# Kernel optimization log

Hardware: AMD Instinct MI355X
Metric: run time of the kernel (lower is better)

## Reference

```python
import numpy as np
import jax, jax.numpy as jnp
from jax import lax

D_MODEL = 1024
BATCH = 2
SEQ = 8192
DEPTH = 2

GRID_W = 64
CTX_LEN = 256
M_HEADS = 4
M_DQK = 128
M_DV = 256
M_CHUNK = 64
M_QK = M_HEADS * M_DQK
M_V = M_HEADS * M_DV
M_GATES = 2 * 2 * M_HEADS
A_HEADS = 8
A_KV_HEADS = 2
A_GROUP = A_HEADS // A_KV_HEADS
A_HD = 128
A_Q = A_HEADS * A_HD
A_KV = A_KV_HEADS * A_HD
Q_BLOCK = 128
ROPE_THETA = 10000.0
C_WIDTH = D_MODEL
CONV_K = 3
D_FF = 4 * D_MODEL
N_MOD = 6
EPS = 1e-6
COL_SIZES = (M_QK, M_QK, M_V, M_V, M_GATES, A_Q, A_KV, A_KV, C_WIDTH, C_WIDTH, C_WIDTH, D_MODEL, D_MODEL, D_MODEL)
IN_COLS = sum(COL_SIZES)


def rms_norm(x, g):
    xf = x.astype(jnp.float32)
    y = xf * lax.rsqrt(jnp.mean(xf * xf, axis=-1, keepdims=True) + EPS)
    return (y * g).astype(x.dtype)


def modulate(x, shift, scale):
    return x * (1 + scale) + shift


def heads(t, n):
    return t.reshape(*t.shape[:-1], n, t.shape[-1] // n)


def split_columns(z):
    return jnp.split(z, np.cumsum(COL_SIZES)[:-1].tolist(), axis=-1)


def axial_rope_tables(n_tokens):
    rows = n_tokens // GRID_W
    row_idx = jnp.repeat(jnp.arange(rows), GRID_W)
    col_idx = jnp.tile(jnp.arange(GRID_W), rows)
    n_freq = A_HD // 4
    inv_freq = ROPE_THETA ** (-jnp.arange(n_freq, dtype=jnp.float32) / n_freq)
    pos = jnp.stack([row_idx, col_idx], axis=-1).astype(jnp.float32)
    ang = pos[:, :, None] * inv_freq
    return jnp.cos(ang), jnp.sin(ang)


def apply_rope(x, cos, sin):
    b, s, h, d = x.shape
    xr = x.astype(jnp.float32).reshape(b, s, h, 2, 2, d // 4)
    x1, x2 = xr[..., 0, :], xr[..., 1, :]
    cs = cos[None, :, None]
    sn = sin[None, :, None]
    out = jnp.stack([x1 * cs - x2 * sn, x1 * sn + x2 * cs], axis=-2)
    return out.reshape(b, s, h, d).astype(x.dtype)


def mlstm_scan(q, k, v, log_i, log_f, state):
    b, h, s, _ = q.shape
    dv = v.shape[-1]
    nc = s // M_CHUNK

    def chunks(t):
        return jnp.moveaxis(t.reshape(b, h, nc, M_CHUNK, *t.shape[3:]), 2, 0)

    tri = jnp.tril(jnp.ones((M_CHUNK, M_CHUNK), dtype=bool))

    def step(carry, inp):
        c_mat, n_vec, m = carry
        qc, kc, vc, ic, fc = inp
        bcum = jnp.cumsum(fc, axis=-1)
        d = jnp.where(tri, bcum[..., :, None] - bcum[..., None, :] + ic[..., None, :], -jnp.inf)
        inter = bcum + m[..., None]
        m_t = jnp.maximum(inter, jnp.max(d, axis=-1))
        w_intra = jnp.exp(d - m_t[..., None])
        w_inter = jnp.exp(inter - m_t)
        s_qk = jnp.einsum('bhtd,bhsd->bhts', qc, kc) * w_intra
        num = jnp.einsum('bhts,bhsv->bhtv', s_qk, vc) + w_inter[..., None] * jnp.einsum('bhtd,bhdv->bhtv', qc, c_mat)
        den = jnp.sum(s_qk, axis=-1) + w_inter * jnp.einsum('bhtd,bhd->bht', qc, n_vec)
        h_out = num / jnp.maximum(jnp.abs(den), jnp.exp(-m_t))[..., None]
        b_last = bcum[..., -1]
        g = b_last[..., None] - bcum + ic
        m_new = jnp.maximum(b_last + m, jnp.max(g, axis=-1))
        w_g = jnp.exp(g - m_new[..., None])
        w_c = jnp.exp(b_last + m - m_new)
        c_new = w_c[..., None, None] * c_mat + jnp.einsum('bhs,bhsd,bhsv->bhdv', w_g, kc, vc)
        n_new = w_c[..., None] * n_vec + jnp.einsum('bhs,bhsd->bhd', w_g, kc)
        return (c_new, n_new, m_new), h_out

    state, hs = lax.scan(step, state, (chunks(q), chunks(k), chunks(v), chunks(log_i), chunks(log_f)))
    return state, jnp.moveaxis(hs, 0, 2).reshape(b, h, s, dv)


def mlstm_inputs(parts, gate_b):
    mq, mk, mv, mg = parts[0], parts[1], parts[2], parts[4]
    bsz, n = mq.shape[:2]

    def hm(t):
        return jnp.swapaxes(heads(t, M_HEADS), 1, 2).astype(jnp.float32)

    gates = (mg.reshape(bsz, n, 2, 2, M_HEADS).astype(jnp.float32) + gate_b).transpose(0, 2, 3, 4, 1)
    return hm(mq) * (M_DQK ** -0.5), hm(mk), hm(mv), gates


def mlstm_bidirectional(q_l, k_l, v_l, g_l, q_c, k_c, v_c, g_c):
    bsz = q_l.shape[0]
    init = (jnp.zeros((bsz, M_HEADS, M_DQK, M_DV), jnp.float32),
            jnp.zeros((bsz, M_HEADS, M_DQK), jnp.float32),
            jnp.zeros((bsz, M_HEADS), jnp.float32))
    outs = []
    for direction in range(2):
        rev = (lambda t: jnp.flip(t, axis=2)) if direction == 1 else (lambda t: t)

        def run(q, k, v, g, state):
            return mlstm_scan(rev(q), rev(k), rev(v), rev(g[:, direction, 0]),
                              rev(jax.nn.log_sigmoid(g[:, direction, 1])), state)

        ctx_state, h_c = run(q_c, k_c, v_c, g_c, init)
        _, h_l = run(q_l, k_l, v_l, g_l, ctx_state)
        outs.append((rev(h_l), rev(h_c)))
    return outs[0][0] + outs[1][0], outs[0][1] + outs[1][1]


def mlstm_output(h, o_pre, gain):
    h = jnp.swapaxes(h, 1, 2)
    h = h * lax.rsqrt(jnp.mean(h * h, axis=-1, keepdims=True) + EPS)
    h = h.reshape(*h.shape[:2], M_V) * gain
    return (h * jax.nn.sigmoid(o_pre.astype(jnp.float32))).astype(o_pre.dtype)


def gqa_attend(q, k, v):
    s = jnp.einsum('bqhgd,bkhd->bhgqk', q, k).astype(jnp.float32) * (A_HD ** -0.5)
    p = jax.nn.softmax(s, axis=-1).astype(v.dtype)
    return jnp.einsum('bhgqk,bkhd->bqhgd', p, v)


def latent_attention(q, k_all, v_all):
    b, s = q.shape[:2]
    nb = s // Q_BLOCK
    qb = jnp.moveaxis(q.reshape(b, nb, Q_BLOCK, A_KV_HEADS, A_GROUP, A_HD), 1, 0)
    out = lax.map(lambda blk: gqa_attend(blk, k_all, v_all), qb)
    return jnp.moveaxis(out, 0, 1).reshape(b, s, A_Q)


def context_attention(q, k, v):
    b, n = q.shape[:2]
    return gqa_attend(q.reshape(b, n, A_KV_HEADS, A_GROUP, A_HD), k, v).reshape(b, n, A_Q)


def attn_q(parts, q_g):
    return rms_norm(heads(parts[5], A_HEADS), q_g)


def attn_kv(parts, k_g):
    return rms_norm(heads(parts[6], A_KV_HEADS), k_g), heads(parts[7], A_KV_HEADS)


def short_conv(u, w):
    up = jnp.pad(u, ((0, 0), (1, 1), (0, 0)))
    return w[0] * up[:, :-2] + w[1] * up[:, 1:-1] + w[2] * up[:, 2:]


def conv_branch(parts, w):
    u, gate_b, gate_c = parts[8], parts[9], parts[10]
    return gate_b * short_conv(gate_c * u, w)


def merge_branches(y_m, y_a, y_c, parts, w_pm, w_pa, w_pc, w_o):
    ga, gb, gc = parts[11], parts[12], parts[13]
    merged = (jax.nn.sigmoid(ga) * (y_m @ w_pm) + jax.nn.sigmoid(gb) * (y_a @ w_pa)
              + jax.nn.sigmoid(gc) * (y_c @ w_pc))
    return merged @ w_o


def squared_relu_mlp(h, w_up, w_down):
    return jnp.square(jax.nn.relu(h @ w_up)) @ w_down


def setup_inputs(seed: int = 0) -> dict:
    key = jax.random.key(seed)
    ks = jax.random.split(key, 24)
    nrm = jax.random.normal
    f32 = jnp.float32
    ib = 0.1 * nrm(ks[8], (DEPTH, 2, 1, M_HEADS), f32)
    fb = 3.0 + jnp.linspace(0.0, 3.0, M_HEADS, dtype=f32)[None, None, None, :] + 0.1 * nrm(ks[9], (DEPTH, 2, 1, M_HEADS), f32)
    return {
        'x': nrm(ks[0], (BATCH, SEQ, D_MODEL), f32),
        'c': nrm(ks[1], (BATCH, D_MODEL), f32),
        'ctx': nrm(ks[2], (BATCH, CTX_LEN, D_MODEL), f32),
        'c_ctx': nrm(ks[3], (D_MODEL,), f32),
        'w_ada': nrm(ks[4], (DEPTH, D_MODEL, N_MOD * D_MODEL), f32) * (0.5 * D_MODEL ** -0.5),
        'b_ada': 0.02 * nrm(ks[5], (DEPTH, N_MOD * D_MODEL), f32),
        'norm1': 1.0 + 0.05 * nrm(ks[6], (DEPTH, D_MODEL), f32),
        'norm2': 1.0 + 0.05 * nrm(ks[7], (DEPTH, D_MODEL), f32),
        'w_in': nrm(ks[10], (DEPTH, D_MODEL, IN_COLS), f32) * D_MODEL ** -0.5,
        'mlstm_gate_b': jnp.concatenate([ib, fb], axis=2),
        'mlstm_norm': 1.0 + 0.05 * nrm(ks[11], (DEPTH, M_V), f32),
        'q_norm': 1.0 + 0.05 * nrm(ks[12], (DEPTH, A_HD), f32),
        'k_norm': 1.0 + 0.05 * nrm(ks[13], (DEPTH, A_HD), f32),
        'conv_w': nrm(ks[14], (DEPTH, CONV_K, C_WIDTH), f32) * CONV_K ** -0.5,
        'w_proj_m': nrm(ks[15], (DEPTH, M_V, D_MODEL), f32) * M_V ** -0.5,
        'w_proj_a': nrm(ks[16], (DEPTH, A_Q, D_MODEL), f32) * A_Q ** -0.5,
        'w_proj_c': nrm(ks[17], (DEPTH, C_WIDTH, D_MODEL), f32) * C_WIDTH ** -0.5,
        'w_out': nrm(ks[18], (DEPTH, D_MODEL, D_MODEL), f32) * D_MODEL ** -0.5,
        'w_up': nrm(ks[19], (DEPTH, D_MODEL, D_FF), f32) * D_MODEL ** -0.5,
        'w_down': nrm(ks[20], (DEPTH, D_FF, D_MODEL), f32) * D_FF ** -0.5,
        'final_norm': 1.0 + 0.05 * nrm(ks[21], (D_MODEL,), f32),
    }


def reference(x, c, ctx, c_ctx, w_ada, b_ada, norm1, norm2, w_in, mlstm_gate_b, mlstm_norm, q_norm, k_norm,
              conv_w, w_proj_m, w_proj_a, w_proj_c, w_out, w_up, w_down, final_norm):
    cos, sin = axial_rope_tables(x.shape[1])
    for layer in range(DEPTH):
        need_ctx = layer < DEPTH - 1
        mod_l = jax.nn.silu(c) @ w_ada[layer] + b_ada[layer]
        mod_c = jax.nn.silu(c_ctx) @ w_ada[layer] + b_ada[layer]
        sh1, sc1, g1, sh2, sc2, g2 = jnp.split(mod_l[:, None, :], N_MOD, axis=-1)
        csh1, csc1, cg1, csh2, csc2, cg2 = jnp.split(mod_c, N_MOD, axis=-1)

        p_l = split_columns(modulate(rms_norm(x, norm1[layer]), sh1, sc1) @ w_in[layer])
        p_c = split_columns(modulate(rms_norm(ctx, norm1[layer]), csh1, csc1) @ w_in[layer])

        mq_l, mk_l, mv_l, mg_l = mlstm_inputs(p_l, mlstm_gate_b[layer])
        mq_c, mk_c, mv_c, mg_c = mlstm_inputs(p_c, mlstm_gate_b[layer])
        hm_l, hm_c = mlstm_bidirectional(mq_l, mk_l, mv_l, mg_l, mq_c, mk_c, mv_c, mg_c)
        ym_l = mlstm_output(hm_l, p_l[3], mlstm_norm[layer])

        aq_l = apply_rope(attn_q(p_l, q_norm[layer]), cos, sin)
        ak_l, av_l = attn_kv(p_l, k_norm[layer])
        ak_l = apply_rope(ak_l, cos, sin)
        ak_c, av_c = attn_kv(p_c, k_norm[layer])
        ya_l = latent_attention(aq_l, jnp.concatenate([ak_c, ak_l], axis=1), jnp.concatenate([av_c, av_l], axis=1))

        yc_l = conv_branch(p_l, conv_w[layer])

        x = x + g1 * merge_branches(ym_l, ya_l, yc_l, p_l, w_proj_m[layer], w_proj_a[layer], w_proj_c[layer], w_out[layer])
        x = x + g2 * squared_relu_mlp(modulate(rms_norm(x, norm2[layer]), sh2, sc2), w_up[layer], w_down[layer])

        if need_ctx:
            ym_c = mlstm_output(hm_c, p_c[3], mlstm_norm[layer])
            ya_c = context_attention(attn_q(p_c, q_norm[layer]), ak_c, av_c)
            yc_c = conv_branch(p_c, conv_w[layer])
            ctx = ctx + cg1 * merge_branches(ym_c, ya_c, yc_c, p_c, w_proj_m[layer], w_proj_a[layer], w_proj_c[layer], w_out[layer])
            ctx = ctx + cg2 * squared_relu_mlp(modulate(rms_norm(ctx, norm2[layer]), csh2, csc2), w_up[layer], w_down[layer])
    return rms_norm(x, final_norm)
```

## Files before the change

kernel.hip:

```cpp
#include <hip/hip_runtime.h>
#include <hip/hip_cooperative_groups.h>
#include <cstdio>
#include <cstdint>
namespace cg = cooperative_groups;

#ifndef MULTI_LAUNCH
#define MULTI_LAUNCH 0
#endif

typedef unsigned short bf16_t;
typedef short s16x8 __attribute__((ext_vector_type(8)));
typedef short s16x4 __attribute__((ext_vector_type(4)));
typedef float f32x4 __attribute__((ext_vector_type(4)));
typedef float f32x2 __attribute__((ext_vector_type(2)));
typedef unsigned u32x4 __attribute__((ext_vector_type(4)));
typedef unsigned u32x2 __attribute__((ext_vector_type(2)));

constexpr int D = 1024, TR = 16896, PB = 8448, NCTX = 256, SEQ = 8192, INC = 10768, DFF = 4096;
constexpr int NMT = TR / 128;
constexpr float EPS = 1e-6f;
constexpr float QSCALE = 0.08838834764831845f * 1.4426950408889634f;
constexpr float MQSCALE = 0.08838834764831845f;

constexpr size_t E1 = (size_t)TR * 1024 * 2;
constexpr size_t OFF_CNT = 0;
constexpr size_t OFF_ROPE = 4096;
constexpr size_t OFF_MOD = OFF_ROPE + 128 * 32 * 8;
constexpr size_t OFF_GATES = OFF_MOD + 2 * 3 * 6144 * 4;
constexpr size_t OFF_CTXB = OFF_GATES + (size_t)TR * 16 * 4;
constexpr size_t OFF_W = OFF_CTXB + (size_t)512 * 1024 * 4;
constexpr size_t W_IN = 0, W_PM = W_IN + (size_t)10752 * 1024 * 2, W_PA = W_PM + 2097152, W_PC = W_PA + 2097152, W_O = W_PC + 2097152,
                 W_UP = W_O + 2097152, W_DN = W_UP + 8388608, W_END = W_DN + 8388608;
constexpr size_t OFF_S = OFF_W + W_END;
constexpr size_t OFF_PO = OFF_S + 8 * E1;
constexpr size_t OFF_ML = OFF_PO + (size_t)2 * 256 * 128 * 128 * 2;
constexpr size_t OFF_GW = OFF_ML + (size_t)2 * 256 * 128 * 8;
constexpr size_t WS_NEED = OFF_GW + (size_t)2 * 16 * 1024 * 4;

struct Params {
  const float *x, *c, *ctx, *c_ctx, *w_ada, *b_ada, *norm1, *norm2, *w_in, *gate_b, *mnorm, *qn, *kn, *conv_w, *wpm, *wpa, *wpc, *wout, *wup, *wdn, *fnorm;
  float* out; char* ws;
};

__device__ __forceinline__ int otid() { int t = threadIdx.x; asm volatile("" : "+v"(t)); return t; }
__device__ __forceinline__ float shx(float x, int m, int lane) { return __builtin_bit_cast(float, __builtin_amdgcn_ds_bpermute((lane ^ m) << 2, __builtin_bit_cast(int, x))); }
__device__ __forceinline__ float shl_(float x, int src) { return __builtin_bit_cast(float, __builtin_amdgcn_ds_bpermute(src << 2, __builtin_bit_cast(int, x))); }
__device__ __forceinline__ bf16_t* slot(const Params& P, int s) { return (bf16_t*)(P.ws + OFF_S + (size_t)s * E1); }
__device__ __forceinline__ bf16_t* wbuf(const Params& P, size_t off) { return (bf16_t*)(P.ws + OFF_W + off); }

__device__ __forceinline__ unsigned pk2(float lo, float hi) { unsigned r; asm("v_cvt_pk_bf16_f32 %0, %1, %2" : "=v"(r) : "v"(lo), "v"(hi)); return r; }
__device__ __forceinline__ bf16_t f2bf(float f) { return (bf16_t)(pk2(f, f) & 0xffffu); }
__device__ __forceinline__ float bflo(unsigned u) { return __uint_as_float(u << 16); }
__device__ __forceinline__ float bfhi(unsigned u) { return __uint_as_float(u & 0xffff0000u); }
__device__ __forceinline__ float sigmoidf_(float x) { return 1.f / (1.f + __expf(-x)); }

__device__ __forceinline__ const float* xsrc_row(const Params& P, bool useInput, int R) {
  const int b = R / PB, p = R - b * PB;
  if (p < NCTX) return (useInput ? P.ctx : (const float*)(P.ws + OFF_CTXB)) + (size_t)(b * NCTX + p) * D;
  return (useInput ? P.x : (const float*)P.out) + (size_t)(b * SEQ + p - NCTX) * D;
}
__device__ __forceinline__ float* xdst_row(const Params& P, int R) {
  const int b = R / PB, p = R - b * PB;
  if (p < NCTX) return (float*)(P.ws + OFF_CTXB) + (size_t)(b * NCTX + p) * D;
  return P.out + (size_t)(b * SEQ + p - NCTX) * D;
}
__device__ __forceinline__ const float* modrow(const Params& P, int layer, int R0) {
  const int b = R0 / PB, p = R0 - b * PB;
  const int mi = (p < NCTX) ? 2 : b;
  return (const float*)(P.ws + OFF_MOD) + (size_t)(layer * 3 + mi) * 6144;
}

constexpr int LDT = 72;
constexpr int LDG = 40;
typedef float f32x16 __attribute__((ext_vector_type(16)));
template <int MW, int NT>
__device__ __forceinline__ void gemm_core(const bf16_t* __restrict__ A, int lda, const bf16_t* __restrict__ Bt, int ldb, int K, f32x16 (&acc)[MW / 2][NT / 2], bf16_t* sm) {
  const int tid = otid(), lane = tid & 63, w = tid >> 6, r = lane & 31, h = lane >> 5;
  const int ldr = tid >> 3, ldk = (tid & 7) * 8;
  constexpr int NA = 2 * MW, NB = NT / 2, LDK = 72;
  u32x4 ra[NA], rb[NB];
  const bf16_t* ap = A + (size_t)ldr * lda + ldk;
  const bf16_t* bp = Bt + (size_t)ldr * ldb + ldk;
  bf16_t* As = sm; bf16_t* Bs = sm + 64 * MW * LDK;
  const int nk = K >> 6;
  auto gload = [&](int kt) {
#pragma unroll
    for (int i = 0; i < NA; ++i) ra[i] = *(const u32x4*)(ap + (size_t)(32 * i) * lda + kt * 64);
#pragma unroll
    for (int i = 0; i < NB; ++i) rb[i] = *(const u32x4*)(bp + (size_t)(32 * i) * ldb + kt * 64);
  };
  gload(0);
  for (int kt = 0; kt < nk; ++kt) {
    __syncthreads();
#pragma unroll
    for (int i = 0; i < NA; ++i) *(u32x4*)(As + (ldr + 32 * i) * LDK + ldk) = ra[i];
#pragma unroll
    for (int i = 0; i < NB; ++i) *(u32x4*)(Bs + (ldr + 32 * i) * LDK + ldk) = rb[i];
    __syncthreads();
    gload(min(kt + 1, nk - 1));
    __builtin_amdgcn_s_setprio(1);
#pragma unroll
    for (int ks = 0; ks < 4; ++ks) {
      s16x8 af[MW / 2], bfr[NT / 2];
#pragma unroll
      for (int m = 0; m < MW / 2; ++m) af[m] = *(const s16x8*)(As + (16 * MW * w + 32 * m + r) * LDK + 16 * ks + 8 * h);
#pragma unroll
      for (int n = 0; n < NT / 2; ++n) bfr[n] = *(const s16x8*)(Bs + (32 * n + r) * LDK + 16 * ks + 8 * h);
#pragma unroll
      for (int m = 0; m < MW / 2; ++m)
#pragma unroll
        for (int n = 0; n < NT / 2; ++n) acc[m][n] = __builtin_amdgcn_mfma_f32_32x32x16_bf16(af[m], bfr[n], acc[m][n], 0, 0, 0);
    }
    __builtin_amdgcn_s_setprio(0);
  }
  __syncthreads();
}

template <int MW, int NT>
__device__ __forceinline__ void zero_acc(f32x16 (&acc)[MW / 2][NT / 2]) {
#pragma unroll
  for (int m = 0; m < MW / 2; ++m)
#pragma unroll
    for (int n = 0; n < NT / 2; ++n)
#pragma unroll
      for (int e = 0; e < 16; ++e) acc[m][n][e] = 0.f;
}
__device__ __forceinline__ int big_R0(int bt) { return (bt >> 5) * PB + NCTX + (bt & 31) * 256; }
__device__ __forceinline__ int small_R0(int st) { return (st >> 1) * PB + (st & 1) * 128; }

__device__ __forceinline__ int winmap(int n) {
  if (n < 3072) return n;
  if (n < 4608) return n + 16;
  if (n < 5632) return 5648 + (n - 4608);
  if (n < 7680) { const int j = (n - 5632) >> 7, c = (n - 5632) & 127; return c < 64 ? 4624 + 64 * j + c : 6672 + 64 * j + (c - 64); }
  return 7696 + (n - 7680);
}
__device__ void convert_tile(const float* __restrict__ src, int lds, int srccol0, bf16_t* __restrict__ dst, int K, int kt, int n0, float* tl) {
  const int tid = otid();
  __syncthreads();
#pragma unroll
  for (int i = 0; i < 4; ++i) {
    const int k = i * 16 + (tid >> 4), n4 = (tid & 15) * 4;
    const f32x4 v = *(const f32x4*)(src + (size_t)(kt * 64 + k) * lds + srccol0 + n4);
    tl[k * 65 + n4] = v[0]; tl[k * 65 + n4 + 1] = v[1]; tl[k * 65 + n4 + 2] = v[2]; tl[k * 65 + n4 + 3] = v[3];
  }
  __syncthreads();
  const int n = tid >> 2, ks = (tid & 3) * 16;
  u32x4 o0, o1;
  o0.x = pk2(tl[(ks + 0) * 65 + n], tl[(ks + 1) * 65 + n]); o0.y = pk2(tl[(ks + 2) * 65 + n], tl[(ks + 3) * 65 + n]);
  o0.z = pk2(tl[(ks + 4) * 65 + n], tl[(ks + 5) * 65 + n]); o0.w = pk2(tl[(ks + 6) * 65 + n], tl[(ks + 7) * 65 + n]);
  o1.x = pk2(tl[(ks + 8) * 65 + n], tl[(ks + 9) * 65 + n]); o1.y = pk2(tl[(ks + 10) * 65 + n], tl[(ks + 11) * 65 + n]);
  o1.z = pk2(tl[(ks + 12) * 65 + n], tl[(ks + 13) * 65 + n]); o1.w = pk2(tl[(ks + 14) * 65 + n], tl[(ks + 15) * 65 + n]);
  bf16_t* d = dst + (size_t)(n0 + n) * K + kt * 64 + ks;
  *(u32x4*)d = o0; *(u32x4*)(d + 8) = o1;
}
constexpr int CONV_A_ITEMS = 2688 + 4 * 256, CONV_B_ITEMS = 2048;
__device__ void convert_item(const Params& P, int layer, int set, int item, float* tl) {
  if (set == 0) {
    if (item < 2688) { const int nt = item % 168, kt = item / 168; convert_tile(P.w_in + (size_t)layer * 1024 * INC, INC, winmap(nt * 64), wbuf(P, W_IN), 1024, kt, nt * 64, tl); return; }
    item -= 2688; const int j = item >> 8, t = item & 255, nt = t & 15, kt = t >> 4;
    const float* src = (j == 0 ? P.wpm : j == 1 ? P.wpa : j == 2 ? P.wpc : P.wout) + (size_t)layer * 1024 * 1024;
    convert_tile(src, 1024, nt * 64, wbuf(P, W_PM + (size_t)j * 2097152), 1024, kt, nt * 64, tl);
  } else {
    if (item < 1024) { const int nt = item & 63, kt = item >> 6; convert_tile(P.wup + (size_t)layer * 1024 * 4096, 4096, nt * 64, wbuf(P, W_UP), 1024, kt, nt * 64, tl); }
    else { item -= 1024; const int nt = item & 15, kt = item >> 4; convert_tile(P.wdn + (size_t)layer * 4096 * 1024, 1024, nt * 64, wbuf(P, W_DN), 4096, kt, nt * 64, tl); }
  }
}

__device__ void mod_item(const Params& P, int item, float* sv) {
  const int tid = otid(), l = item / 96, j0 = (item % 96) * 64;
  __syncthreads();
  for (int idx = tid; idx < 3072; idx += 256) { const int mi = idx >> 10, k = idx & 1023; const float v = mi < 2 ? P.c[mi * 1024 + k] : P.c_ctx[k]; sv[idx] = v / (1.f + __expf(-v)); }
  __syncthreads();
  const int cl = tid & 15, kg = tid >> 4;
  f32x4 a0 = {0.f, 0.f, 0.f, 0.f}, a1 = a0, a2 = a0;
  const float* wp = P.w_ada + ((size_t)l * 1024 + kg * 64) * 6144 + j0 + 4 * cl;
#pragma unroll 8
  for (int k = 0; k < 64; ++k) {
    const f32x4 wv = *(const f32x4*)(wp + (size_t)k * 6144);
    a0 += wv * sv[kg * 64 + k]; a1 += wv * sv[1024 + kg * 64 + k]; a2 += wv * sv[2048 + kg * 64 + k];
  }
  float* red = sv + 3072;
  *(f32x4*)(red + (kg * 3 + 0) * 64 + 4 * cl) = a0; *(f32x4*)(red + (kg * 3 + 1) * 64 + 4 * cl) = a1; *(f32x4*)(red + (kg * 3 + 2) * 64 + 4 * cl) = a2;
  __syncthreads();
  if (tid < 192) { const int m = tid >> 6, jl = tid & 63; float sacc = P.b_ada[l * 6144 + j0 + jl];
#pragma unroll
    for (int q = 0; q < 16; ++q) sacc += red[(q * 3 + m) * 64 + jl];
    ((float*)(P.ws + OFF_MOD))[(size_t)(l * 3 + m) * 6144 + j0 + jl] = sacc; }
}
__device__ void rope_item(const Params& P) {
  const int tid = otid();
  f32x2* rt = (f32x2*)(P.ws + OFF_ROPE);
  for (int e = tid; e < 4096; e += 256) {
    const int pos = e >> 5, f = e & 31;
    double inv = 1.0; for (int q = 0; q < f; ++q) inv *= 0.7498942093324559;
    const float invf = (float)inv; const float angf = (float)pos * invf;
    const double x = (double)angf;
    const double n = rint(x / 6.283185307179586), r = x - n * 6.283185307179586, r2 = r * r;
    double ts = 1.0, tc = 1.0, ss = 1.0, sc = 1.0;
    for (int k = 1; k <= 14; ++k) { tc *= -r2 / (double)((2 * k - 1) * (2 * k)); sc += tc; ts *= -r2 / (double)((2 * k) * (2 * k + 1)); ss += ts; }
    rt[e] = (f32x2){(float)sc, (float)(r * ss)};
  }
}
__device__ void phase_prologue(const Params& P, char* sm) {
  for (int i = blockIdx.x * 256 + otid(); i < 512 * 1024 / 4; i += gridDim.x * 256) ((f32x4*)(P.ws + OFF_CTXB))[i] = ((const f32x4*)P.ctx)[i];
  const int NI = 192 + 1 + 2 + CONV_A_ITEMS + CONV_B_ITEMS;
  for (int it = blockIdx.x; it < NI; it += gridDim.x) {
    if (it < 192) mod_item(P, it, (float*)sm);
    else if (it == 192) rope_item(P);
    else if (it < 195) {
      const int l = it - 193;
      const float* wi = P.w_in + (size_t)l * 1024 * INC + 3072; float* gw = (float*)(P.ws + OFF_GW) + l * 16384;
      for (int idx = otid(); idx < 16384; idx += 256) { const int k = idx >> 4, j = idx & 15; gw[j * 1024 + k] = wi[(size_t)k * INC + j]; }
    }
    else if (it < 195 + CONV_A_ITEMS) convert_item(P, 0, 0, it - 195, (float*)sm);
    else convert_item(P, 0, 1, it - 195 - CONV_A_ITEMS, (float*)sm);
  }
}

__device__ void phase_norm(const Params& P, int layer, int which, char* smc) {
  float* wgt = (float*)smc;
  const int tid = otid(), lane = tid & 63, w = tid >> 6;
  if (which == 0) {
    const f32x4* gw = (const f32x4*)(P.ws + OFF_GW) + layer * 4096;
#pragma unroll
    for (int i = 0; i < 16; ++i) ((f32x4*)wgt)[tid + 256 * i] = gw[tid + 256 * i];
    __syncthreads();
  }
  const float* gvec = (which == 0 ? P.norm1 : P.norm2) + layer * 1024;
  bf16_t* hout = slot(P, 0);
  auto loadrow = [&](int R, f32x4 (&xv)[4]) {
    const float* xr = (which == 0) ? xsrc_row(P, layer == 0, R) : (const float*)xdst_row(P, R);
#pragma unroll
    for (int i = 0; i < 4; ++i) xv[i] = *(const f32x4*)(xr + 256 * i + lane * 4);
  };
  const int rstride = gridDim.x * 4;
  f32x4 xn[4];
  int R = blockIdx.x * 4 + w;
  if (R < TR) loadrow(R, xn);
  for (; R < TR; R += rstride) {
    f32x4 xv[4];
#pragma unroll
    for (int i = 0; i < 4; ++i) xv[i] = xn[i];
    if (R + rstride < TR) loadrow(R + rstride, xn);
    const int b = R / PB, p = R - b * PB;
    if (layer == 1 && which == 1 && p < NCTX) continue;
    const float* mod = (const float*)(P.ws + OFF_MOD) + (size_t)(layer * 3 + (p < NCTX ? 2 : b)) * 6144 + (which == 0 ? 0 : 3072);
    f32x4 gv4[4], sh4[4], sc4[4];
#pragma unroll
    for (int i = 0; i < 4; ++i) { const int col = 256 * i + lane * 4; gv4[i] = *(const f32x4*)(gvec + col); sh4[i] = *(const f32x4*)(mod + col); sc4[i] = *(const f32x4*)(mod + 1024 + col); }
    float ss = 0.f;
#pragma unroll
    for (int i = 0; i < 4; ++i) ss += xv[i][0] * xv[i][0] + xv[i][1] * xv[i][1] + xv[i][2] * xv[i][2] + xv[i][3] * xv[i][3];
#pragma unroll
    for (int o = 32; o >= 1; o >>= 1) ss += shx(ss, o, lane);
    const float rstd = rsqrtf(ss * (1.f / 1024.f) + EPS);
#pragma unroll
    for (int i = 0; i < 4; ++i) {
#pragma unroll
      for (int e = 0; e < 4; ++e) xv[i][e] = (xv[i][e] * rstd * gv4[i][e]) * (1.f + sc4[i][e]) + sh4[i][e];
    }
#pragma unroll
    for (int i = 0; i < 4; ++i) {
      u32x2 o; o.x = pk2(xv[i][0], xv[i][1]); o.y = pk2(xv[i][2], xv[i][3]);
      *(u32x2*)(hout + (size_t)R * 1024 + 256 * i + lane * 4) = o;
    }
    if (which == 0) {
      float sj[16];
#pragma unroll
      for (int j = 0; j < 16; ++j) {
        float sacc = 0.f;
#pragma unroll
        for (int i = 0; i < 4; ++i) { const f32x4 wv = *(const f32x4*)(wgt + j * 1024 + 256 * i + lane * 4); sacc += xv[i][0] * wv[0] + xv[i][1] * wv[1] + xv[i][2] * wv[2] + xv[i][3] * wv[3]; }
        sj[j] = sacc;
      }
      const bool b5 = lane & 32, b4 = lane & 16, b3 = lane & 8, b2 = lane & 4;
      float a8[8], a4[4], a2[2];
#pragma unroll
      for (int j = 0; j < 8; ++j) { const float keep = b5 ? sj[8 + j] : sj[j], send = b5 ? sj[j] : sj[8 + j]; a8[j] = keep + shx(send, 32, lane); }
#pragma unroll
      for (int j = 0; j < 4; ++j) { const float keep = b4 ? a8[4 + j] : a8[j], send = b4 ? a8[j] : a8[4 + j]; a4[j] = keep + shx(send, 16, lane); }
#pragma unroll
      for (int j = 0; j < 2; ++j) { const float keep = b3 ? a4[2 + j] : a4[j], send = b3 ? a4[j] : a4[2 + j]; a2[j] = keep + shx(send, 8, lane); }
      float e = (b2 ? a2[1] : a2[0]) + shx(b2 ? a2[0] : a2[1], 4, lane);
      e += shx(e, 1, lane); e += shx(e, 2, lane);
      if ((lane & 3) == 0) ((float*)(P.ws + OFF_GATES))[(size_t)R * 16 + (lane >> 2)] = e + P.gate_b[layer * 16 + (lane >> 2)];
    }
  }
  if (which == 1 && layer == 0) { for (int it = blockIdx.x; it < CONV_A_ITEMS; it += gridDim.x) convert_item(P, 1, 0, it, (float*)smc); }
  if (which == 0 && layer == 1) { for (int it = blockIdx.x; it < CONV_B_ITEMS; it += gridDim.x) convert_item(P, 1, 1, it, (float*)smc); }
}

__device__ __forceinline__ bool gemm_unit(int i, int NTN, bool withCtx, bool& isBig, int& R0, int& nt) {
  const int x = blockIdx.x & 7, loc = blockIdx.x >> 3, nloc = gridDim.x >> 3;
  int j = loc + i * nloc;
  if (j < 8 * NTN) {
    const int jl = j & 63;
    isBig = true; nt = (j >> 6) * 8 + ((jl & 1) | ((jl >> 4) << 1)); R0 = big_R0(8 * x + ((jl >> 1) & 7)); return true;
  }
  j -= 8 * NTN;
  if (!withCtx) return false;
  const int sidx = x + 8 * j;
  if (sidx >= 4 * NTN) return false;
  isBig = false; nt = sidx % NTN; R0 = small_R0(sidx / NTN); return true;
}

template <int NT>
__device__ __forceinline__ void flush_pass(const bf16_t* smw, bf16_t* dst, int ld, int lane) {
  constexpr int LDW = 16 * NT + 8, CPR = 2 * NT;
#pragma unroll
  for (int j = 0; j < NT; ++j) {
    const int c = lane + 64 * j, row = c / CPR, cc = c % CPR;
    const u32x4 v = *(const u32x4*)(smw + row * LDW + cc * 8);
    *(u32x4*)(dst + (size_t)row * ld + cc * 8) = v;
  }
}
template <int MW, int LD>
__device__ __forceinline__ void store_nat(const f32x16 (&acc)[MW / 2][4], bf16_t* base, float scale, bf16_t* sm, int w, int lane) {
  const int r = lane & 31, h = lane >> 5;
  bf16_t* smw = sm + w * 32 * 136;
#pragma unroll
  for (int m = 0; m < MW / 2; ++m) {
#pragma unroll
    for (int q = 0; q < 4; ++q)
#pragma unroll
      for (int i = 0; i < 4; ++i)
#pragma unroll
        for (int n = 0; n < 4; ++n) smw[(8 * q + 4 * h + i) * 136 + 32 * n + r] = f2bf(acc[m][n][4 * q + i] * scale);
    flush_pass<8>(smw, base + (size_t)(16 * MW * w + 32 * m) * LD, LD, lane);
  }
}
template <int MW>
__device__ __forceinline__ void store_tr(const f32x16 (&acc)[MW / 2][4], bf16_t* base, int w, int lane) {
  const int r = lane & 31, h = lane >> 5;
  bf16_t* p = base + (size_t)r * PB + 16 * MW * w + 4 * h;
#pragma unroll
  for (int m = 0; m < MW / 2; ++m)
#pragma unroll
    for (int n = 0; n < 4; ++n)
#pragma unroll
      for (int q = 0; q < 4; ++q) { u32x2 o; o.x = pk2(acc[m][n][4 * q], acc[m][n][4 * q + 1]); o.y = pk2(acc[m][n][4 * q + 2], acc[m][n][4 * q + 3]); *(u32x2*)(p + (size_t)(32 * n) * PB + 32 * m + 8 * q) = o; }
}
template <int MW>
__device__ __forceinline__ void inproj_tile(const Params& P, int layer, int R0, int nt_, bf16_t* sm) {
  const int tid = otid(), lane = tid & 63, w = tid >> 6, r = lane & 31, h = lane >> 5;
  const bf16_t* h1 = slot(P, 0);
  const bf16_t* WinT = wbuf(P, W_IN);
  bf16_t* cu = slot(P, 1); bf16_t* cB = slot(P, 2);
  bf16_t* mq = slot(P, 3); bf16_t* mk = mq + (size_t)TR * 512;
  bf16_t* mkT = slot(P, 4); bf16_t* ak = mkT + (size_t)TR * 512; bf16_t* avT = ak + (size_t)TR * 256;
  bf16_t* mvT = slot(P, 5); bf16_t* mo = slot(P, 6); bf16_t* aq = slot(P, 7);
  const f32x2* rope = (const f32x2*)(P.ws + OFF_ROPE);
  f32x16 acc[MW / 2][4]; zero_acc<MW, 8>(acc);
  gemm_core<MW, 8>(h1 + (size_t)R0 * 1024, 1024, WinT + (size_t)nt_ * 128 * 1024, 1024, 1024, acc, sm);
  const int b = R0 / PB, p0 = R0 - b * PB, rw = 16 * MW * w;
  if (nt_ < 4) store_nat<MW, 512>(acc, mq + (size_t)R0 * 512 + nt_ * 128, MQSCALE, sm, w, lane);
  else if (nt_ < 8) { store_nat<MW, 512>(acc, mk + (size_t)R0 * 512 + (nt_ - 4) * 128, 1.f, sm, w, lane); store_tr<MW>(acc, mkT + (size_t)(b * 512 + (nt_ - 4) * 128) * PB + p0, w, lane); }
  else if (nt_ < 16) store_tr<MW>(acc, mvT + (size_t)(b * 1024 + (nt_ - 8) * 128) * PB + p0, w, lane);
  else if (nt_ < 24) store_nat<MW, 1024>(acc, mo + (size_t)R0 * 1024 + (nt_ - 16) * 128, 1.f, sm, w, lane);
  else if (nt_ < 34) {
    const bool isq = nt_ < 32;
    const float* gn = (isq ? P.qn : P.kn) + layer * 128;
    float gv[4];
#pragma unroll
    for (int n = 0; n < 4; ++n) gv[n] = gn[32 * n + r];
    const float scale = isq ? QSCALE : 1.f;
    bf16_t* smw = sm + w * 32 * 136;
#pragma unroll
    for (int m = 0; m < MW / 2; ++m) {
#pragma unroll
      for (int q = 0; q < 4; ++q)
#pragma unroll
        for (int i = 0; i < 4; ++i) {
          float v[4]; float ss = 0.f;
#pragma unroll
          for (int n = 0; n < 4; ++n) { v[n] = acc[m][n][4 * q + i]; ss += v[n] * v[n]; }
          ss += shx(ss, 1, lane); ss += shx(ss, 2, lane); ss += shx(ss, 4, lane); ss += shx(ss, 8, lane); ss += shx(ss, 16, lane);
          const float rstd = rsqrtf(ss * (1.f / 128.f) + EPS);
#pragma unroll
          for (int n = 0; n < 4; ++n) v[n] = v[n] * rstd * gv[n];
          if (p0 >= NCTX) {
            const int sidx = p0 - NCTX + rw + 32 * m + 8 * q + 4 * h + i, ri = sidx >> 6, ci = sidx & 63;
            const f32x2 a = rope[ri * 32 + r]; const float x1 = v[0], x2 = v[1];
            v[0] = x1 * a.x - x2 * a.y; v[1] = x1 * a.y + x2 * a.x;
            const f32x2 c2 = rope[ci * 32 + r]; const float y1 = v[2], y2 = v[3];
            v[2] = y1 * c2.x - y2 * c2.y; v[3] = y1 * c2.y + y2 * c2.x;
          }
#pragma unroll
          for (int n = 0; n < 4; ++n) smw[(8 * q + 4 * h + i) * 136 + 32 * n + r] = f2bf(v[n] * scale);
        }
      if (isq) flush_pass<8>(smw, aq + (size_t)(R0 + rw + 32 * m) * 1024 + (nt_ - 24) * 128, 1024, lane);
      else flush_pass<8>(smw, ak + (size_t)(R0 + rw + 32 * m) * 256 + (nt_ - 32) * 128, 256, lane);
    }
  }
  else if (nt_ < 36) store_tr<MW>(acc, avT + (size_t)(b * 256 + (nt_ - 34) * 128) * PB + p0, w, lane);
  else if (nt_ < 44) store_nat<MW, 1024>(acc, cB + (size_t)R0 * 1024 + (nt_ - 36) * 128, 1.f, sm, w, lane);
  else {
    bf16_t* smw = sm + w * 32 * 72;
#pragma unroll
    for (int m = 0; m < MW / 2; ++m) {
#pragma unroll
      for (int q = 0; q < 4; ++q)
#pragma unroll
        for (int i = 0; i < 4; ++i)
#pragma unroll
          for (int n = 0; n < 2; ++n) smw[(8 * q + 4 * h + i) * 72 + 32 * n + r] = f2bf(acc[m][n][4 * q + i] * acc[m][n + 2][4 * q + i]);
      flush_pass<4>(smw, cu + (size_t)(R0 + rw + 32 * m) * 1024 + 64 * (nt_ - 44), 1024, lane);
    }
  }
}
__device__ void phase_inproj(const Params& P, int layer, char* smc) {
  bf16_t* sm = (bf16_t*)smc;
  for (int i = 0;; ++i) {
    bool big; int R0, nt;
    if (!gemm_unit(i, 60, true, big, R0, nt)) break;
    if (big) inproj_tile<4>(P, layer, R0, nt, sm); else inproj_tile<2>(P, layer, R0, nt, sm);
  }
}

__device__ void phase_conv(const Params& P, int layer) {
  const bf16_t* cu = slot(P, 1); bf16_t* cB = slot(P, 2);
  const float* cw = P.conv_w + (size_t)layer * 3 * 1024;
  const int tid = otid();
  const int stride = gridDim.x * 256;
  int idx = blockIdx.x * 256 + tid;
  const int ch = (idx & 127) * 8;
  float w0[8], w1[8], w2[8];
#pragma unroll
  for (int e = 0; e < 8; ++e) { w0[e] = cw[ch + e]; w1[e] = cw[1024 + ch + e]; w2[e] = cw[2048 + ch + e]; }
  const u32x4 z = {0u, 0u, 0u, 0u};
  auto loaditem = [&](int id, u32x4& c0, u32x4& c1, u32x4& c2, u32x4& bg) {
    const int R = id >> 7, p = R % PB;
    const bool hasL = !(p == 0 || p == NCTX), hasR = !(p == NCTX - 1 || p == PB - 1);
    c1 = *(const u32x4*)(cu + (size_t)R * 1024 + ch);
    c0 = hasL ? *(const u32x4*)(cu + (size_t)(R - 1) * 1024 + ch) : z;
    c2 = hasR ? *(const u32x4*)(cu + (size_t)(R + 1) * 1024 + ch) : z;
    bg = *(const u32x4*)(cB + (size_t)R * 1024 + ch);
  };
  u32x4 n0 = z, n1 = z, n2 = z, nb = z;
  if (idx < TR * 128) loaditem(idx, n0, n1, n2, nb);
  for (; idx < TR * 128; idx += stride) {
    const u32x4 c0 = n0, c1 = n1, c2 = n2, bg = nb;
    if (idx + stride < TR * 128) loaditem(idx + stride, n0, n1, n2, nb);
    u32x4 o;
#pragma unroll
    for (int q = 0; q < 4; ++q) {
      const float lo = bflo(bg[q]) * (w0[2 * q] * bflo(c0[q]) + w1[2 * q] * bflo(c1[q]) + w2[2 * q] * bflo(c2[q]));
      const float hi = bfhi(bg[q]) * (w0[2 * q + 1] * bfhi(c0[q]) + w1[2 * q + 1] * bfhi(c1[q]) + w2[2 * q + 1] * bfhi(c2[q]));
      o[q] = pk2(lo, hi);
    }
    *(u32x4*)(cB + (size_t)(idx >> 7) * 1024 + ch) = o;
  }
}

constexpr int ML_QS = 0, ML_KS = 8704, ML_KW = 17408, ML_VT = 26624, ML_CT = 30080, ML_VEC_B = 73216;
__device__ void mlstm_run(const Params& P, int wg, char* smc) {
  bf16_t* sm = (bf16_t*)smc;
  bf16_t* Qs = sm + ML_QS; bf16_t* Ks = sm + ML_KS; bf16_t* KWt = sm + ML_KW; bf16_t* Vt = sm + ML_VT; bf16_t* Ct = sm + ML_CT; bf16_t* Ps = Ks;
  float* Arow = (float*)(smc + ML_VEC_B); float* Bcol = Arow + 64; float* avec = Bcol + 64; float* wkv = avec + 64; float* eFs = wkv + 64;
  const int tid = otid(), lane = tid & 63, w = tid >> 6, lr = lane & 15, g = lane >> 4;
  const int slice = wg & 7, dir = (wg >> 3) & 1, h = (wg >> 4) & 3, b = wg >> 6, v0 = slice * 32;
  const bf16_t* mq = slot(P, 3); const bf16_t* mk = mq + (size_t)TR * 512; const bf16_t* mkT = slot(P, 4); const bf16_t* mvT = slot(P, 5);
  const float* G = (const float*)(P.ws + OFF_GATES);
  bf16_t* hdir = slot(P, dir == 0 ? 1 : 0);
  __syncthreads();
  for (int idx = tid; idx < 16 * LDT; idx += 256) Vt[32 * LDT + idx] = (idx < LDT) ? (bf16_t)0x3F80 : (bf16_t)0;
  f32x4 Cacc[2][3];
#pragma unroll
  for (int a = 0; a < 2; ++a)
#pragma unroll
    for (int n = 0; n < 3; ++n) Cacc[a][n] = (f32x4){0.f, 0.f, 0.f, 0.f};
  u32x4 rq[4], rk[4], rkt[4], rvt; float gi = 0.f, gf = 0.f;
  const int qs_r = tid >> 4, qs_c = (tid & 15) * 8;
  const int kt_d = tid >> 3, kt_s = (tid & 7) * 8;
  auto chunk_p0 = [&](int n) { const int c = (dir == 0) ? n : (n < 4 ? 3 - n : 135 - n); return c * 64; };
  auto prefetch = [&](int n) {
    const int p0 = chunk_p0(n); const size_t R0 = (size_t)b * PB + p0;
#pragma unroll
    for (int i = 0; i < 4; ++i) {
      rq[i] = *(const u32x4*)(mq + (R0 + qs_r + 16 * i) * 512 + h * 128 + qs_c);
      rk[i] = *(const u32x4*)(mk + (R0 + qs_r + 16 * i) * 512 + h * 128 + qs_c);
      rkt[i] = *(const u32x4*)(mkT + (size_t)(b * 512 + h * 128 + kt_d + 32 * i) * PB + p0 + kt_s);
    }
    rvt = *(const u32x4*)(mvT + (size_t)(b * 1024 + h * 256 + v0 + kt_d) * PB + p0 + kt_s);
    if (tid < 64) { gi = G[(R0 + tid) * 16 + dir * 8 + h]; gf = G[(R0 + tid) * 16 + dir * 8 + 4 + h]; }
  };
  prefetch(0);
  for (int n = 0; n < 132; ++n) {
    const int p0 = chunk_p0(n); const size_t R0 = (size_t)b * PB + p0;
    __syncthreads();
#pragma unroll
    for (int i = 0; i < 4; ++i) { *(u32x4*)(Qs + (qs_r + 16 * i) * 136 + qs_c) = rq[i]; *(u32x4*)(Ks + (qs_r + 16 * i) * 136 + qs_c) = rk[i]; }
    *(u32x4*)(Vt + kt_d * LDT + kt_s) = rvt;
#pragma unroll
    for (int a = 0; a < 2; ++a)
#pragma unroll
      for (int nv = 0; nv < 3; ++nv) { u32x2 o; o.x = pk2(Cacc[a][nv][0], Cacc[a][nv][1]); o.y = pk2(Cacc[a][nv][2], Cacc[a][nv][3]);
        *(u32x2*)(Ct + (16 * nv + lr) * 136 + 16 * (2 * w + a) + 4 * g) = o; }
    if (w == 0) {
      const float lf = fminf(gf, 0.f) - __logf(1.f + __expf(-fabsf(gf)));
      float bc = lf;
#pragma unroll
      for (int off = 1; off < 64; off <<= 1) {
        const float o = shl_(bc, ((dir == 0) ? lane - off : lane + off) & 63);
        const bool ok = (dir == 0) ? (lane >= off) : (lane + off < 64);
        if (ok) bc += o;
      }
      const float Ftot = shl_(bc, dir == 0 ? 63 : 0);
      Arow[lane] = bc; Bcol[lane] = gi - bc; avec[lane] = __expf(bc); wkv[lane] = __expf(Ftot - bc + gi);
      if (lane == 0) eFs[0] = __expf(Ftot);
    }
    __syncthreads();
    {
      const f32x4 wa = *(const f32x4*)(wkv + kt_s), wb = *(const f32x4*)(wkv + kt_s + 4);
#pragma unroll
      for (int i = 0; i < 4; ++i) {
        u32x4 o;
        o.x = pk2(bflo(rkt[i].x) * wa[0], bfhi(rkt[i].x) * wa[1]); o.y = pk2(bflo(rkt[i].y) * wa[2], bfhi(rkt[i].y) * wa[3]);
        o.z = pk2(bflo(rkt[i].z) * wb[0], bfhi(rkt[i].z) * wb[1]); o.w = pk2(bflo(rkt[i].w) * wb[2], bfhi(rkt[i].w) * wb[3]);
        *(u32x4*)(KWt + (kt_d + 32 * i) * LDT + kt_s) = o;
      }
    }
    s16x8 qf[4];
#pragma unroll
    for (int ks = 0; ks < 4; ++ks) qf[ks] = *(const s16x8*)(Qs + (16 * w + lr) * 136 + 32 * ks + 8 * g);
    f32x4 sT[4];
#pragma unroll
    for (int st = 0; st < 4; ++st) {
      sT[st] = (f32x4){0.f, 0.f, 0.f, 0.f};
#pragma unroll
      for (int ks = 0; ks < 4; ++ks) { const s16x8 kf = *(const s16x8*)(Ks + (16 * st + lr) * 136 + 32 * ks + 8 * g); sT[st] = __builtin_amdgcn_mfma_f32_16x16x32_bf16(kf, qf[ks], sT[st], 0, 0, 0); }
    }
    {
      const int t = 16 * w + lr; const float ar = Arow[t];
#pragma unroll
      for (int st = 0; st < 4; ++st) {
        const f32x4 bc4 = *(const f32x4*)(Bcol + 16 * st + 4 * g);
#pragma unroll
        for (int i = 0; i < 4; ++i) {
          const int s = 16 * st + 4 * g + i;
          const bool ok = (dir == 0) ? (s <= t) : (s >= t);
          sT[st][i] = ok ? sT[st][i] * __expf(ar + bc4[i]) : 0.f;
        }
      }
    }
    __syncthreads();
    if (n + 1 < 132) prefetch(n + 1);
    s16x8 vf[3][2];
#pragma unroll
    for (int nv = 0; nv < 3; ++nv)
#pragma unroll
      for (int sg = 0; sg < 2; ++sg) {
        const u32x2 lo = *(const u32x2*)(Vt + (16 * nv + lr) * LDT + 32 * sg + 4 * g), hi = *(const u32x2*)(Vt + (16 * nv + lr) * LDT + 32 * sg + 16 + 4 * g);
        u32x4 vv; vv.x = lo.x; vv.y = lo.y; vv.z = hi.x; vv.w = hi.y; vf[nv][sg] = __builtin_bit_cast(s16x8, vv);
      }
    f32x4 hI[3], hC[3];
#pragma unroll
    for (int nv = 0; nv < 3; ++nv) { hI[nv] = (f32x4){0.f, 0.f, 0.f, 0.f}; hC[nv] = (f32x4){0.f, 0.f, 0.f, 0.f}; }
#pragma unroll
    for (int sg = 0; sg < 2; ++sg) {
      u32x4 pk; pk.x = pk2(sT[2 * sg][0], sT[2 * sg][1]); pk.y = pk2(sT[2 * sg][2], sT[2 * sg][3]); pk.z = pk2(sT[2 * sg + 1][0], sT[2 * sg + 1][1]); pk.w = pk2(sT[2 * sg + 1][2], sT[2 * sg + 1][3]);
      const s16x8 pf = __builtin_bit_cast(s16x8, pk);
#pragma unroll
      for (int nv = 0; nv < 3; ++nv) hI[nv] = __builtin_amdgcn_mfma_f32_16x16x32_bf16(pf, vf[nv][sg], hI[nv], 0, 0, 0);
    }
#pragma unroll
    for (int ks = 0; ks < 4; ++ks)
#pragma unroll
      for (int nv = 0; nv < 3; ++nv) { const s16x8 cf = *(const s16x8*)(Ct + (16 * nv + lr) * 136 + 32 * ks + 8 * g); hC[nv] = __builtin_amdgcn_mfma_f32_16x16x32_bf16(qf[ks], cf, hC[nv], 0, 0, 0); }
    {
      const f32x4 av4 = *(const f32x4*)(avec + 16 * w + 4 * g);
#pragma unroll
      for (int i = 0; i < 4; ++i) {
        const float den = hI[2][i] + av4[i] * hC[2][i];
        const float dn = shl_(den, lane & 48);
        const float inv = 1.f / fmaxf(fabsf(dn), 1.f);
#pragma unroll
        for (int nv = 0; nv < 2; ++nv) hdir[(R0 + 16 * w + 4 * g + i) * 1024 + h * 256 + v0 + 16 * nv + lr] = f2bf((hI[nv][i] + av4[i] * hC[nv][i]) * inv);
      }
    }
    {
      const float ef = eFs[0];
#pragma unroll
      for (int a = 0; a < 2; ++a) {
#pragma unroll
        for (int nv = 0; nv < 3; ++nv) Cacc[a][nv] = Cacc[a][nv] * ef;
#pragma unroll
        for (int sg = 0; sg < 2; ++sg) {
          const u32x2 klo = *(const u32x2*)(KWt + (16 * (2 * w + a) + lr) * LDT + 32 * sg + 4 * g), khi = *(const u32x2*)(KWt + (16 * (2 * w + a) + lr) * LDT + 32 * sg + 16 + 4 * g);
          u32x4 kk; kk.x = klo.x; kk.y = klo.y; kk.z = khi.x; kk.w = khi.y; const s16x8 kw = __builtin_bit_cast(s16x8, kk);
#pragma unroll
          for (int nv = 0; nv < 3; ++nv) Cacc[a][nv] = __builtin_amdgcn_mfma_f32_16x16x32_bf16(kw, vf[nv][sg], Cacc[a][nv], 0, 0, 0);
        }
      }
    }
  }
}

#define YA_DST(P, l) slot(P, 7)
__device__ void attn_unit(const Params& P, int layer_, int u, int half, char* smc) {
  constexpr int LDV = 68;
  bf16_t* Ksm = (bf16_t*)smc;
  bf16_t* Vsm = Ksm + 64 * 136;
  const int tid = otid(), lane = tid & 63, w = tid >> 6, r = lane & 31, h = lane >> 5;
  int b, head, pq0, nkeys;
  if (u < 1024) { b = u >> 9; head = (u >> 6) & 7; pq0 = NCTX + 128 * (u & 63); nkeys = PB; }
  else { const int v = u - 1024; b = v >> 4; head = (v >> 1) & 7; pq0 = 128 * (v & 1); nkeys = NCTX; }
  const int kvh = head >> 2;
  const int kbeg = half > 0 ? half * (PB / 4) : 0, kend = half >= 0 ? (half + 1) * (PB / 4) : nkeys;
  bf16_t* aq = slot(P, 7);
  const bf16_t* ak = slot(P, 4) + (size_t)TR * 512; const bf16_t* avT = ak + (size_t)TR * 256;
  constexpr int ABUF = 64 * 136 + 128 * LDV;
  s16x8 qf[8];
#pragma unroll
  for (int ks = 0; ks < 8; ++ks) qf[ks] = *(const s16x8*)(aq + (size_t)(b * PB + pq0 + 32 * w + r) * 1024 + head * 128 + 16 * ks + 8 * h);
  f32x16 O[4];
#pragma unroll
  for (int d = 0; d < 4; ++d)
#pragma unroll
    for (int e = 0; e < 16; ++e) O[d][e] = 0.f;
  float mrun = 0.f, lrun = 0.f;
  f32x16 cinit;
#pragma unroll
  for (int e = 0; e < 16; ++e) cinit[e] = 0.f;
  const int k_r = tid >> 4, k_c = (tid & 15) * 8, v_d = tid >> 3, v_c = (tid & 7) * 8;
  const bf16_t* kp = ak + (size_t)(b * PB + kbeg + k_r) * 256 + kvh * 128 + k_c;
  const bf16_t* vp = avT + (size_t)(b * 256 + kvh * 128 + v_d) * PB + kbeg + v_c;
  const int nkt = kend - kbeg;
  u32x4 rk[4], rv[4];
  auto stage = [&](bf16_t* Kd, bf16_t* Vd) {
#pragma unroll
    for (int i = 0; i < 4; ++i) {
      *(u32x4*)(Kd + (k_r + 16 * i) * 136 + k_c) = rk[i];
      u32x2 lo, hi; lo.x = rv[i].x; lo.y = rv[i].y; hi.x = rv[i].z; hi.y = rv[i].w;
      *(u32x2*)(Vd + (v_d + 32 * i) * LDV + v_c) = lo; *(u32x2*)(Vd + (v_d + 32 * i) * LDV + v_c + 4) = hi;
    }
  };
#pragma unroll
  for (int i = 0; i < 4; ++i) { rk[i] = *(const u32x4*)(kp + (size_t)(16 * i) * 256); rv[i] = *(const u32x4*)(vp + (size_t)(32 * i) * PB); }
  __syncthreads();
  stage(Ksm, Vsm);
  if (64 < nkt) {
#pragma unroll
    for (int i = 0; i < 4; ++i) { rk[i] = *(const u32x4*)(kp + (size_t)(64 + 16 * i) * 256); rv[i] = *(const u32x4*)(vp + (size_t)(32 * i) * PB + 64); }
  }
  __syncthreads();
  for (int k0 = 0; k0 < nkt; k0 += 64) {
    const int cb = (k0 >> 6) & 1;
    const bf16_t* Kc = Ksm + cb * ABUF; const bf16_t* Vc = Vsm + cb * ABUF;
    if (k0 + 64 < nkt) {
      stage(Ksm + (cb ^ 1) * ABUF, Vsm + (cb ^ 1) * ABUF);
      if (k0 + 128 < nkt) {
#pragma unroll
        for (int i = 0; i < 4; ++i) { rk[i] = *(const u32x4*)(kp + (size_t)(k0 + 128 + 16 * i) * 256); rv[i] = *(const u32x4*)(vp + (size_t)(32 * i) * PB + k0 + 128); }
      }
    }
    f32x16 S[2];
#pragma unroll
    for (int ks = 0; ks < 8; ++ks)
#pragma unroll
      for (int m = 0; m < 2; ++m) {
        const s16x8 kf = *(const s16x8*)(Kc + (32 * m + r) * 136 + 16 * ks + 8 * h);
        S[m] = __builtin_amdgcn_mfma_f32_32x32x16_bf16(kf, qf[ks], ks == 0 ? cinit : S[m], 0, 0, 0);
      }
    __builtin_amdgcn_sched_barrier(0);
    float mx = -1e30f;
#pragma unroll
    for (int m = 0; m < 2; ++m)
#pragma unroll
      for (int e = 0; e < 16; ++e) mx = fmaxf(mx, S[m][e]);
    mx = fmaxf(mx, shx(mx, 32, lane));
    if (__builtin_amdgcn_ballot_w64(mx > 8.f) != 0ull) {
      const float dlt = fmaxf(mx, 0.f), alpha = __builtin_amdgcn_exp2f(-dlt);
      mrun += dlt; lrun *= alpha;
#pragma unroll
      for (int d = 0; d < 4; ++d) O[d] = O[d] * alpha;
#pragma unroll
      for (int m = 0; m < 2; ++m)
#pragma unroll
        for (int e = 0; e < 16; ++e) S[m][e] -= dlt;
#pragma unroll
      for (int e = 0; e < 16; ++e) cinit[e] = -mrun;
    }
    float ls = 0.f;
#pragma unroll
    for (int m = 0; m < 2; ++m)
#pragma unroll
      for (int e = 0; e < 16; ++e) { const float pv = __builtin_amdgcn_exp2f(S[m][e]); S[m][e] = pv; ls += pv; }
    lrun += ls;
    s16x8 pf[2][2];
#pragma unroll
    for (int m = 0; m < 2; ++m)
#pragma unroll
      for (int sg = 0; sg < 2; ++sg) {
        u32x4 pk; pk.x = pk2(S[m][8 * sg + 0], S[m][8 * sg + 1]); pk.y = pk2(S[m][8 * sg + 2], S[m][8 * sg + 3]);
        pk.z = pk2(S[m][8 * sg + 4], S[m][8 * sg + 5]); pk.w = pk2(S[m][8 * sg + 6], S[m][8 * sg + 7]);
        pf[m][sg] = __builtin_bit_cast(s16x8, pk);
      }
// ... 383 lines not shown
```

Baseline: 4.759 ms.

## Stage transposed in-projection stores through LDS and reorder prologue work items

The transposed stores for mLSTM k/v and attention v now go through a per-wave LDS staging buffer. Each wave writes 16-byte chunks that are contiguous along the token axis, replacing the old scattered 8-byte writes with a large row stride. The adaLN modulation reduction is reworked to scalar per-column loads with 4 k-groups instead of 16. The prologue item order is changed so that weight conversion items are scheduled first. The LDS staging adds shared-memory traffic and assumes the extra region fits in the existing allocation.

```diff
diff --git a/kernel.hip b/kernel.hip
--- a/kernel.hip
+++ b/kernel.hip
@@ -172,21 +172,17 @@
   __syncthreads();
   for (int idx = tid; idx < 3072; idx += 256) { const int mi = idx >> 10, k = idx & 1023; const float v = mi < 2 ? P.c[mi * 1024 + k] : P.c_ctx[k]; sv[idx] = v / (1.f + __expf(-v)); }
   __syncthreads();
-  const int cl = tid & 15, kg = tid >> 4;
-  f32x4 a0 = {0.f, 0.f, 0.f, 0.f}, a1 = a0, a2 = a0;
-  const float* wp = P.w_ada + ((size_t)l * 1024 + kg * 64) * 6144 + j0 + 4 * cl;
+  const int kg = tid >> 6, jl = tid & 63;
+  float a0 = 0.f, a1 = 0.f, a2 = 0.f;
+  const float* wp = P.w_ada + ((size_t)l * 1024 + kg * 256) * 6144 + j0 + jl;
 #pragma unroll 8
-  for (int k = 0; k < 64; ++k) {
-    const f32x4 wv = *(const f32x4*)(wp + (size_t)k * 6144);
-    a0 += wv * sv[kg * 64 + k]; a1 += wv * sv[1024 + kg * 64 + k]; a2 += wv * sv[2048 + kg * 64 + k];
-  }
+  for (int k = 0; k < 256; ++k) { const float wv = wp[(size_t)k * 6144]; a0 += sv[kg * 256 + k] * wv; a1 += sv[1024 + kg * 256 + k] * wv; a2 += sv[2048 + kg * 256 + k] * wv; }
   float* red = sv + 3072;
-  *(f32x4*)(red + (kg * 3 + 0) * 64 + 4 * cl) = a0; *(f32x4*)(red + (kg * 3 + 1) * 64 + 4 * cl) = a1; *(f32x4*)(red + (kg * 3 + 2) * 64 + 4 * cl) = a2;
+  red[(kg * 3 + 0) * 64 + jl] = a0; red[(kg * 3 + 1) * 64 + jl] = a1; red[(kg * 3 + 2) * 64 + jl] = a2;
   __syncthreads();
-  if (tid < 192) { const int m = tid >> 6, jl = tid & 63; float sacc = P.b_ada[l * 6144 + j0 + jl];
-#pragma unroll
-    for (int q = 0; q < 16; ++q) sacc += red[(q * 3 + m) * 64 + jl];
-    ((float*)(P.ws + OFF_MOD))[(size_t)(l * 3 + m) * 6144 + j0 + jl] = sacc; }
+  if (tid < 192) { const int m = tid >> 6; float s = P.b_ada[l * 6144 + j0 + jl];
+    for (int q = 0; q < 4; ++q) s += red[(q * 3 + m) * 64 + jl];
+    ((float*)(P.ws + OFF_MOD))[(size_t)(l * 3 + m) * 6144 + j0 + jl] = s; }
 }
 __device__ void rope_item(const Params& P) {
   const int tid = otid();
@@ -204,17 +200,17 @@
 }
 __device__ void phase_prologue(const Params& P, char* sm) {
   for (int i = blockIdx.x * 256 + otid(); i < 512 * 1024 / 4; i += gridDim.x * 256) ((f32x4*)(P.ws + OFF_CTXB))[i] = ((const f32x4*)P.ctx)[i];
-  const int NI = 192 + 1 + 2 + CONV_A_ITEMS + CONV_B_ITEMS;
+  const int NI = CONV_A_ITEMS + CONV_B_ITEMS + 192 + 1 + 2;
   for (int it = blockIdx.x; it < NI; it += gridDim.x) {
-    if (it < 192) mod_item(P, it, (float*)sm);
-    else if (it == 192) rope_item(P);
-    else if (it < 195) {
-      const int l = it - 193;
+    if (it < CONV_A_ITEMS) convert_item(P, 0, 0, it, (float*)sm);
+    else if (it < CONV_A_ITEMS + CONV_B_ITEMS) convert_item(P, 0, 1, it - CONV_A_ITEMS, (float*)sm);
+    else if (it < CONV_A_ITEMS + CONV_B_ITEMS + 192) mod_item(P, it - CONV_A_ITEMS - CONV_B_ITEMS, (float*)sm);
+    else if (it == CONV_A_ITEMS + CONV_B_ITEMS + 192) rope_item(P);
+    else {
+      const int l = it - (CONV_A_ITEMS + CONV_B_ITEMS + 193);
       const float* wi = P.w_in + (size_t)l * 1024 * INC + 3072; float* gw = (float*)(P.ws + OFF_GW) + l * 16384;
       for (int idx = otid(); idx < 16384; idx += 256) { const int k = idx >> 4, j = idx & 15; gw[j * 1024 + k] = wi[(size_t)k * INC + j]; }
     }
-    else if (it < 195 + CONV_A_ITEMS) convert_item(P, 0, 0, it - 195, (float*)sm);
-    else convert_item(P, 0, 1, it - 195 - CONV_A_ITEMS, (float*)sm);
   }
 }
 
@@ -331,15 +327,28 @@
   }
 }
 template <int MW>
-__device__ __forceinline__ void store_tr(const f32x16 (&acc)[MW / 2][4], bf16_t* base, int w, int lane) {
+__device__ __forceinline__ void store_tr(const f32x16 (&acc)[MW / 2][4], bf16_t* base, bf16_t* sm, int w, int lane) {
   const int r = lane & 31, h = lane >> 5;
-  bf16_t* p = base + (size_t)r * PB + 16 * MW * w + 4 * h;
-#pragma unroll
-  for (int m = 0; m < MW / 2; ++m)
-#pragma unroll
-    for (int n = 0; n < 4; ++n)
-#pragma unroll
-      for (int q = 0; q < 4; ++q) { u32x2 o; o.x = pk2(acc[m][n][4 * q], acc[m][n][4 * q + 1]); o.y = pk2(acc[m][n][4 * q + 2], acc[m][n][4 * q + 3]); *(u32x2*)(p + (size_t)(32 * n) * PB + 32 * m + 8 * q) = o; }
+  constexpr int TOK = 16 * MW, LDW = TOK + 8, CPR = TOK / 8;
+  bf16_t* smw = sm + 4 * 32 * 136 + w * 64 * 72;
+#pragma unroll
+  for (int ps = 0; ps < 2; ++ps) {
+#pragma unroll
+    for (int nn = 0; nn < 2; ++nn)
+#pragma unroll
+      for (int m = 0; m < MW / 2; ++m)
+#pragma unroll
+        for (int q = 0; q < 4; ++q) {
+          u32x2 o; o.x = pk2(acc[m][2 * ps + nn][4 * q], acc[m][2 * ps + nn][4 * q + 1]); o.y = pk2(acc[m][2 * ps + nn][4 * q + 2], acc[m][2 * ps + nn][4 * q + 3]);
+          *(u32x2*)(smw + (32 * nn + r) * LDW + 32 * m + 8 * q + 4 * h) = o;
+        }
+#pragma unroll
+    for (int j = 0; j < CPR; ++j) {
+      const int c = lane + 64 * j, row = c / CPR, cc = c % CPR;
+      const u32x4 v = *(const u32x4*)(smw + row * LDW + cc * 8);
+      *(u32x4*)(base + (size_t)(64 * ps + row) * PB + 16 * MW * w + cc * 8) = v;
+    }
+  }
 }
 template <int MW>
 __device__ __forceinline__ void inproj_tile(const Params& P, int layer, int R0, int nt_, bf16_t* sm) {
@@ -355,8 +364,8 @@
   gemm_core<MW, 8>(h1 + (size_t)R0 * 1024, 1024, WinT + (size_t)nt_ * 128 * 1024, 1024, 1024, acc, sm);
   const int b = R0 / PB, p0 = R0 - b * PB, rw = 16 * MW * w;
   if (nt_ < 4) store_nat<MW, 512>(acc, mq + (size_t)R0 * 512 + nt_ * 128, MQSCALE, sm, w, lane);
-  else if (nt_ < 8) { store_nat<MW, 512>(acc, mk + (size_t)R0 * 512 + (nt_ - 4) * 128, 1.f, sm, w, lane); store_tr<MW>(acc, mkT + (size_t)(b * 512 + (nt_ - 4) * 128) * PB + p0, w, lane); }
-  else if (nt_ < 16) store_tr<MW>(acc, mvT + (size_t)(b * 1024 + (nt_ - 8) * 128) * PB + p0, w, lane);
+  else if (nt_ < 8) { store_nat<MW, 512>(acc, mk + (size_t)R0 * 512 + (nt_ - 4) * 128, 1.f, sm, w, lane); store_tr<MW>(acc, mkT + (size_t)(b * 512 + (nt_ - 4) * 128) * PB + p0, sm, w, lane); }
+  else if (nt_ < 16) store_tr<MW>(acc, mvT + (size_t)(b * 1024 + (nt_ - 8) * 128) * PB + p0, sm, w, lane);
   else if (nt_ < 24) store_nat<MW, 1024>(acc, mo + (size_t)R0 * 1024 + (nt_ - 16) * 128, 1.f, sm, w, lane);
   else if (nt_ < 34) {
     const bool isq = nt_ < 32;
@@ -393,7 +402,7 @@
       else flush_pass<8>(smw, ak + (size_t)(R0 + rw + 32 * m) * 256 + (nt_ - 32) * 128, 256, lane);
     }
   }
-  else if (nt_ < 36) store_tr<MW>(acc, avT + (size_t)(b * 256 + (nt_ - 34) * 128) * PB + p0, w, lane);
+  else if (nt_ < 36) store_tr<MW>(acc, avT + (size_t)(b * 256 + (nt_ - 34) * 128) * PB + p0, sm, w, lane);
   else if (nt_ < 44) store_nat<MW, 1024>(acc, cB + (size_t)R0 * 1024 + (nt_ - 36) * 128, 1.f, sm, w, lane);
   else {
     bf16_t* smw = sm + w * 32 * 72;
```

After: 4.747 ms. Within noise of the previous version (-0.3%).
